# Kernel optimization log

Measured on AMD Instinct MI355X. Metric: run time of the kernel, lower is better.

The kernel has to match this reference:

```python
"""Conditioned hybrid decoder layer with parallel head groups (Hymba-style).

Per layer (pre-RMSNorm, adaLN shift/scale/gate from a per-sequence condition c):
  x += 1/2 * gate1 * SwiGLU_1(mod(norm(x)))                    (macaron half-step FFN)
  h  = mod(norm(x)); one input projection -> column groups for
       [SWA-GQA q | k | v | MLA q-latent | MLA kv-latent | MLA rope-key]
       group A: sliding-window (128) GQA with per-head sinks + shared T5 rel-pos bias
       group B: multi-head latent attention (low-rank q / kv, decoupled rotary key)
  x += gate2 * W_o [A_out ; B_out]                             (concat over head groups)
  x += 1/2 * gate3 * SwiGLU_2(mod(norm(x)))                    (macaron half-step FFN)
final RMSNorm.
Inputs: x (BATCH, SEQ, D_MODEL) f32, c (BATCH, D_MODEL) f32, weights.
Output: (BATCH, SEQ, D_MODEL).
"""
import math
import jax, jax.numpy as jnp
from jax import lax
import numpy as np

D_MODEL = 1024
BATCH = 8
SEQ = 2048
DEPTH = 1

EPS = 1e-6
D_FF = 2816
FFN_RES_WEIGHT = 0.5
N_MOD = 9

SWA_HEADS = 8
SWA_KV_HEADS = 2
SWA_HEAD_DIM = 64
SWA_GROUP = SWA_HEADS // SWA_KV_HEADS
WINDOW = 128

MLA_HEADS = 4
MLA_Q_RANK = 256
MLA_KV_RANK = 128
MLA_NOPE = 128
MLA_ROPE = 64
MLA_V = 128
ROPE_THETA = 10000.0
Q_BLOCK = 128

NUM_BUCKETS = 32
MAX_DISTANCE = 128

IN_SPLITS = (SWA_HEADS * SWA_HEAD_DIM, SWA_KV_HEADS * SWA_HEAD_DIM, SWA_KV_HEADS * SWA_HEAD_DIM,
             MLA_Q_RANK, MLA_KV_RANK, MLA_ROPE)
D_IN = sum(IN_SPLITS)
MIX_OUT = SWA_HEADS * SWA_HEAD_DIM + MLA_HEADS * MLA_V


def rms_norm(x, g):
    xf = x.astype(jnp.float32)
    y = xf * lax.rsqrt(jnp.mean(xf * xf, axis=-1, keepdims=True) + EPS)
    return (y * g.astype(jnp.float32)).astype(x.dtype)


def modulate(h, shift, scale):
    return h * (1 + scale[:, None, :]) + shift[:, None, :]


def swiglu(h, w_gate, w_up, w_down):
    return (jax.nn.silu(h @ w_gate) * (h @ w_up)) @ w_down


def t5_bucket(dist):
    """Causal T5 bucket of non-negative distance q_pos - k_pos."""
    max_exact = NUM_BUCKETS // 2
    n = jnp.maximum(dist, 0)
    nf = jnp.maximum(n, 1).astype(jnp.float32)
    large = max_exact + (jnp.log(nf / max_exact) / math.log(MAX_DISTANCE / max_exact)
                         * (NUM_BUCKETS - max_exact)).astype(jnp.int32)
    large = jnp.minimum(large, NUM_BUCKETS - 1)
    return jnp.where(n < max_exact, n, large)


def rope_tables(seq, dim):
    inv = ROPE_THETA ** (-jnp.arange(0, dim, 2, dtype=jnp.float32) / dim)
    ang = jnp.arange(seq, dtype=jnp.float32)[:, None] * inv[None, :]
    return jnp.cos(ang), jnp.sin(ang)


def apply_rope(x, cos, sin):
    c = cos[None, :, None, :].astype(x.dtype)
    s = sin[None, :, None, :].astype(x.dtype)
    x1, x2 = jnp.split(x, 2, axis=-1)
    return jnp.concatenate([x1 * c - x2 * s, x2 * c + x1 * s], axis=-1)


def sliding_window_gqa(q, k, v, sinks, rel_bias):
    """q: (B,S,HQ,Dh); k,v: (B,S,HKV,Dh); banded blocks of WINDOW queries x 2*WINDOW keys."""
    B, S = q.shape[0], q.shape[1]
    nb = S // WINDOW
    qb = q.reshape(B, nb, WINDOW, SWA_KV_HEADS, SWA_GROUP, SWA_HEAD_DIM)
    kb = k.reshape(B, nb, WINDOW, SWA_KV_HEADS, SWA_HEAD_DIM)
    vb = v.reshape(B, nb, WINDOW, SWA_KV_HEADS, SWA_HEAD_DIM)
    pad_k = jnp.zeros_like(kb[:, :1])
    kk = jnp.concatenate([jnp.concatenate([pad_k, kb[:, :-1]], axis=1), kb], axis=2)
    vv = jnp.concatenate([jnp.concatenate([jnp.zeros_like(vb[:, :1]), vb[:, :-1]], axis=1), vb], axis=2)

    s = jnp.einsum('bnqhgd,bnkhd->bnhgqk', qb, kk).astype(jnp.float32) * (SWA_HEAD_DIM ** -0.5)

    qi = jnp.arange(WINDOW)[:, None]
    kj = jnp.arange(2 * WINDOW)[None, :]
    dist = qi + WINDOW - kj
    band = (dist >= 0) & (dist < WINDOW)
    blk = jnp.arange(nb)[:, None]
    key_ok = (blk > 0) | (jnp.arange(2 * WINDOW)[None, :] >= WINDOW)
    valid = band[None, :, :] & key_ok[:, None, :]

    bias = rel_bias.astype(jnp.float32)[t5_bucket(dist)]
    bias = bias.transpose(2, 0, 1).reshape(SWA_KV_HEADS, SWA_GROUP, WINDOW, 2 * WINDOW)
    s = jnp.where(valid[None, :, None, None], s + bias[None, None], -jnp.inf)

    sink = jnp.broadcast_to(sinks.astype(jnp.float32).reshape(1, 1, SWA_KV_HEADS, SWA_GROUP, 1, 1),
                            s.shape[:-1] + (1,))
    p = jax.nn.softmax(jnp.concatenate([s, sink], axis=-1), axis=-1)[..., :-1]
    o = jnp.einsum('bnhgqk,bnkhd->bnqhgd', p.astype(vv.dtype), vv)
    return o.reshape(B, S, SWA_HEADS * SWA_HEAD_DIM)


def mla_attention(q_lat, kv_lat, k_rope, q_norm, kv_norm, w_uq, w_ukv):
    """q_lat: (B,S,Rq); kv_lat: (B,S,Rkv); k_rope: (B,S,ROPE) shared over heads."""
    B, S = q_lat.shape[0], q_lat.shape[1]
    cos, sin = rope_tables(S, MLA_ROPE)
    q = (rms_norm(q_lat, q_norm) @ w_uq).reshape(B, S, MLA_HEADS, MLA_NOPE + MLA_ROPE)
    q_nope, q_rope = q[..., :MLA_NOPE], apply_rope(q[..., MLA_NOPE:], cos, sin)
    kv = (rms_norm(kv_lat, kv_norm) @ w_ukv).reshape(B, S, MLA_HEADS, MLA_NOPE + MLA_V)
    k_nope, v = kv[..., :MLA_NOPE], kv[..., MLA_NOPE:]
    k_r = apply_rope(k_rope[:, :, None, :], cos, sin)[:, :, 0, :]
    scale = (MLA_NOPE + MLA_ROPE) ** -0.5

    nb = S // Q_BLOCK
    qn = q_nope.reshape(B, nb, Q_BLOCK, MLA_HEADS, MLA_NOPE).transpose(1, 0, 2, 3, 4)
    qr = q_rope.reshape(B, nb, Q_BLOCK, MLA_HEADS, MLA_ROPE).transpose(1, 0, 2, 3, 4)
    kpos = jnp.arange(S)

    def one_block(args):
        qn_b, qr_b, i = args
        s = (jnp.einsum('bqhd,bkhd->bhqk', qn_b, k_nope)
             + jnp.einsum('bqhd,bkd->bhqk', qr_b, k_r)).astype(jnp.float32) * scale
        qpos = i * Q_BLOCK + jnp.arange(Q_BLOCK)
        s = jnp.where(kpos[None, :] <= qpos[:, None], s, -jnp.inf)
        p = jax.nn.softmax(s, axis=-1).astype(v.dtype)
        return jnp.einsum('bhqk,bkhd->bqhd', p, v)

    o = lax.map(one_block, (qn, qr, jnp.arange(nb)))
    return o.transpose(1, 0, 2, 3, 4).reshape(B, S, MLA_HEADS * MLA_V)


def token_mixing(h, w_in, q_norm, kv_norm, w_uq, w_ukv, sinks, w_o, rel_bias):
    B, S = h.shape[0], h.shape[1]
    proj = h @ w_in
    idx = np.cumsum(IN_SPLITS)[:-1].tolist()
    q_a, k_a, v_a, q_lat, kv_lat, k_rope = jnp.split(proj, idx, axis=-1)
    out_a = sliding_window_gqa(q_a.reshape(B, S, SWA_HEADS, SWA_HEAD_DIM),
                               k_a.reshape(B, S, SWA_KV_HEADS, SWA_HEAD_DIM),
                               v_a.reshape(B, S, SWA_KV_HEADS, SWA_HEAD_DIM),
                               sinks, rel_bias)
    out_b = mla_attention(q_lat, kv_lat, k_rope, q_norm, kv_norm, w_uq, w_ukv)
    return jnp.concatenate([out_a, out_b], axis=-1) @ w_o


def setup_inputs(seed: int = 0) -> dict:
    key = jax.random.key(seed)
    ks = jax.random.split(key, 24)
    L, D = DEPTH, D_MODEL

    def w(k, shape, fan_in):
        return jax.random.normal(k, shape, jnp.float32) * fan_in ** -0.5

    def gain(k, shape):
        return 1.0 + 0.05 * jax.random.normal(k, shape, jnp.float32)

    return {
        "x": jax.random.normal(ks[0], (BATCH, SEQ, D), jnp.float32),
        "c": jax.random.normal(ks[1], (BATCH, D), jnp.float32),
        "w_mod": w(ks[2], (L, D, N_MOD * D), D) * 0.5,
        "b_mod": 0.02 * jax.random.normal(ks[3], (L, N_MOD * D), jnp.float32),
        "norm_ffn1": gain(ks[4], (L, D)),
        "ffn1_gate": w(ks[5], (L, D, D_FF), D),
        "ffn1_up": w(ks[6], (L, D, D_FF), D),
        "ffn1_down": w(ks[7], (L, D_FF, D), D_FF),
        "norm_mix": gain(ks[8], (L, D)),
        "w_in": w(ks[9], (L, D, D_IN), D),
        "q_norm": gain(ks[10], (L, MLA_Q_RANK)),
        "kv_norm": gain(ks[11], (L, MLA_KV_RANK)),
        "w_uq": w(ks[12], (L, MLA_Q_RANK, MLA_HEADS * (MLA_NOPE + MLA_ROPE)), MLA_Q_RANK),
        "w_ukv": w(ks[13], (L, MLA_KV_RANK, MLA_HEADS * (MLA_NOPE + MLA_V)), MLA_KV_RANK),
        "sinks": 0.5 * jax.random.normal(ks[14], (L, SWA_HEADS), jnp.float32),
        "w_o": w(ks[15], (L, MIX_OUT, D), MIX_OUT),
        "norm_ffn2": gain(ks[16], (L, D)),
        "ffn2_gate": w(ks[17], (L, D, D_FF), D),
        "ffn2_up": w(ks[18], (L, D, D_FF), D),
        "ffn2_down": w(ks[19], (L, D_FF, D), D_FF),
        "rel_bias": 0.5 * jax.random.normal(ks[20], (NUM_BUCKETS, SWA_HEADS), jnp.float32),
        "norm_final": gain(ks[21], (D,)),
    }


def reference(x, c, w_mod, b_mod, norm_ffn1, ffn1_gate, ffn1_up, ffn1_down, norm_mix, w_in,
              q_norm, kv_norm, w_uq, w_ukv, sinks, w_o, norm_ffn2, ffn2_gate, ffn2_up, ffn2_down,
              rel_bias, norm_final):
    c_act = jax.nn.silu(c)
    for l in range(DEPTH):
        mod = c_act @ w_mod[l] + b_mod[l]
        sh1, sc1, g1, sh2, sc2, g2, sh3, sc3, g3 = jnp.split(mod, N_MOD, axis=-1)

        h = modulate(rms_norm(x, norm_ffn1[l]), sh1, sc1)
        x = x + FFN_RES_WEIGHT * g1[:, None, :] * swiglu(h, ffn1_gate[l], ffn1_up[l], ffn1_down[l])

        h = modulate(rms_norm(x, norm_mix[l]), sh2, sc2)
        x = x + g2[:, None, :] * token_mixing(h, w_in[l], q_norm[l], kv_norm[l], w_uq[l], w_ukv[l],
                                              sinks[l], w_o[l], rel_bias)

        h = modulate(rms_norm(x, norm_ffn2[l]), sh3, sc3)
        x = x + FFN_RES_WEIGHT * g3[:, None, :] * swiglu(h, ffn2_gate[l], ffn2_up[l], ffn2_down[l])
    return rms_norm(x, norm_final)
```

## Files before the change

### kernel.hip

```cpp
#include <hip/hip_runtime.h>
#include <cstdio>
#include <cstdint>

namespace pg8 {
#define PG8_LAS __attribute__((address_space(3)))
typedef unsigned short bf16_t;
typedef short bf16x8 __attribute__((ext_vector_type(8)));
typedef float f32x4 __attribute__((ext_vector_type(4)));
typedef unsigned u32x4 __attribute__((ext_vector_type(4)));
constexpr int BM = 256, BK = 64, HALF = 128, HTB = HALF * BK * 2  , STAGE_BYTES = 8 * HTB, NXCD = 8, WGM = 8;

__host__ __device__ __forceinline__ int lds_byte(int r, int c) { const int st = (r >> 4) * 2 + (c >> 5), rr = r & 15, cc = c & 31, ob = rr * 64 + cc * 2; return st * 1024 + (ob ^ (((ob >> 9) & 1) << 5)); }
__host__ __device__ __forceinline__ void stage_rc(int b, int& R, int& C) { const int st = b / 1024, sb = b % 1024, swz = sb ^ (((sb >> 9) & 1) << 5); R = (st >> 1) * 16 + swz / 64; C = (st & 1) * 32 + (swz % 64) / 2; }
__host__ __device__ __forceinline__ int perm32(int rho) { const int n = rho >> 4, i = rho & 15; return 8 * (i >> 2) + 4 * n + (i & 3); }

struct Unit { int pm, pn; };
struct Gemm { const bf16_t* A; const bf16_t* Bt; int M, N, K, lda; };

struct StaticOrder {
    int nM, nN, nwg, G, c;
    __host__ __device__ void init(int M, int N, int G_, int c_) { nM = M / BM; nN = N / BM; nwg = nM * nN; G = G_; c = c_; }
    __host__ __device__ bool next(int i, Unit& u) const {
        const long L = (long)i * G + c; if (L >= nwg) return false;
        int wgid = (int)L; { const int q = nwg / NXCD, r = nwg % NXCD, xcd = wgid % NXCD, off = wgid / NXCD; wgid = (xcd < r ? xcd * (q + 1) : r * (q + 1) + (xcd - r) * q) + off; }
// ... 233 lines not shown
            PG8_BAR; PG8_WAIT_L(0); PG8_MMA(1, 0, At, B0); PG8_BAR; PG8_SCHED;
            PG8_STAGE(PG8_SB(0, 1), b2 + hstep, voffB);
            PG8_WAIT_V(6); PG8_BAR; PG8_MMA(1, 1, At, B1); PG8_BAR;
            PG8_LDB(B0, 1, 0); PG8_SCHED; PG8_LDA(At, 1, 0); PG8_STAGE(PG8_SA(0, 1), a2 + hstepA, voffA);
            PG8_WAIT_L(8); PG8_BAR; PG8_WAIT_L(0); PG8_MMA(0, 0, At, B0); PG8_BAR; PG8_SCHED;
            PG8_LDB(B1, 1, 1); PG8_STAGE(PG8_SB(1, 0), b3, voffB);
            PG8_BAR; PG8_WAIT_L(0); PG8_MMA(0, 1, At, B1); PG8_BAR;
            PG8_LDA(At, 1, 1); PG8_STAGE(PG8_SA(1, 0), a3, voffA);
            PG8_BAR; PG8_WAIT_L(0); PG8_MMA(1, 0, At, B0); PG8_BAR; PG8_SCHED;
            PG8_STAGE(PG8_SB(1, 1), b3 + hstep, voffB);
            PG8_WAIT_V(6); PG8_BAR; PG8_MMA(1, 1, At, B1); PG8_BAR;
            }
        }
        if constexpr (ALIGN_EPI) { if (wr == 0) PG8_BAR; }
        E(acc, cur, wr, wc, fr, fq); S.done(cur);
        if (!has_next) break;
#pragma unroll
        for (int a = 0; a < 2; ++a)
#pragma unroll
            for (int b = 0; b < 2; ++b)
#pragma unroll
                for (int m = 0; m < 4; ++m)
#pragma unroll
                    for (int n = 0; n < 2; ++n) acc[a][b][m][n] = (f32x4){0.f, 0.f, 0.f, 0.f};
        cur = nxt; cA = nA; cB = nB; ++ui;
        if constexpr (ALIGN_EPI) { if (wr == 1) PG8_BAR; }
    }
    PG8_WAIT_V(0);
    if constexpr (!ALIGN_EPI) { if (wr == 0) PG8_BAR; }
    PG8_BAR;
#undef PG8_SA
#undef PG8_SB
#undef PG8_STAGE
#undef PG8_LDA
#undef PG8_LDB
#undef PG8_MMA
#undef PG8_WAIT_V
#undef PG8_WAIT_L
#undef PG8_BAR
#undef PG8_SCHED
}
}

namespace att {
#define ATT_LAS __attribute__((address_space(3)))
typedef unsigned short bf16_t;
typedef short bf16x8 __attribute__((ext_vector_type(8)));
typedef short s16x4 __attribute__((ext_vector_type(4)));
typedef float f32x16 __attribute__((ext_vector_type(16)));
typedef unsigned u32x4 __attribute__((ext_vector_type(4)));
#define ATT_SBAR() __builtin_amdgcn_sched_barrier(0)
__device__ __forceinline__ int crow(int r, int hi) { return (r & 3) + 8 * (r >> 2) + 4 * hi; }
__device__ __forceinline__ unsigned cvtpk(float lo, float hi) { unsigned r; asm volatile("v_cvt_pk_bf16_f32 %0, %1, %2" : "=v"(r) : "v"(lo), "v"(hi)); return r; }
template <int D> __device__ __forceinline__ int kswz(int row, int chunk) { return row * (D * 2) + ((chunk * 16) ^ ((row & 7) << 4)); }
template <int NCB> __device__ __forceinline__ int v_st(int k, int c) { const int kk = (k & ~0xC) | ((k & 4) << 1) | ((k & 8) >> 1); return ((kk >> 3) * NCB + (c >> 5)) * 512 + ((kk & 7) * 32 + (c & 31)) * 2; }
__device__ __forceinline__ int v_rd_base(int lane) { return ((lane & 3) << 3) | (((lane >> 2) & 3) << 6) | (((lane >> 4) & 1) << 5) | (((lane >> 5) & 1) << 8); }

template <int DN, int DR, int DV, bool SWA>
struct Body {
    static constexpr int KN_B = 64 * DN * 2, KR_B = 64 * DR * 2, V_B = 64 * DV * 2, K_B = KN_B + KR_B, BUF_B = K_B + V_B;
    static constexpr int NCB = DV / 32, GS = NCB * 512;
    static constexpr int NQ = (DN + DR) / 16;
    static constexpr int NCH_KN = 64 * DN / 8 / 512, NCH_KR = (DR > 0) ? 1 : 0, NCH_V = 64 * DV / 8 / 512;
    static constexpr int OFF_SCR = 2 * BUF_B, OFF_BIAS = OFF_SCR + 8 * 256, LDS_TOTAL = OFF_BIAS + 384 * 4;
    static_assert(DR == 0 || DR == 64, "rope dims");

    struct Stage { bf16x8 kn[NCH_KN]; bf16x8 kr[NCH_KR ? NCH_KR : 1]; bf16x8 v[NCH_V]; };

    __device__ static __forceinline__ void stage_load(Stage& S, const bf16_t* KN, int knp, const bf16_t* KR, int krp, const bf16_t* V, int vp, int kb, int tid) {
#pragma unroll
        for (int i = 0; i < NCH_KN; ++i) { const int ci = tid + 512 * i, row = ci / (DN / 8), ch = ci % (DN / 8); S.kn[i] = *(const bf16x8*)(KN + (size_t)(kb + row) * knp + ch * 8); }
        if constexpr (DR > 0) { const int row = tid >> 3, ch = tid & 7; S.kr[0] = *(const bf16x8*)(KR + (size_t)(kb + row) * krp + ch * 8); }
#pragma unroll
        for (int i = 0; i < NCH_V; ++i) { const int ci = tid + 512 * i, row = ci / (DV / 8), ch = ci % (DV / 8); S.v[i] = *(const bf16x8*)(V + (size_t)(kb + row) * vp + ch * 8); }
    }
    __device__ static __forceinline__ void stage_write(const Stage& S, ATT_LAS char* lds, int cur, int tid) {
        ATT_LAS char* kbuf = lds + 2 * V_B + cur * K_B; ATT_LAS char* vbuf = lds + cur * V_B;
#pragma unroll
        for (int i = 0; i < NCH_KN; ++i) { const int ci = tid + 512 * i, row = ci / (DN / 8), ch = ci % (DN / 8); *(ATT_LAS bf16x8*)(kbuf + kswz<DN>(row, ch)) = S.kn[i]; }
        if constexpr (DR > 0) { const int row = tid >> 3, ch = tid & 7; *(ATT_LAS bf16x8*)(kbuf + KN_B + kswz<64>(row, ch)) = S.kr[0]; }
#pragma unroll
        for (int i = 0; i < NCH_V; ++i) { const int ci = tid + 512 * i, row = ci / (DV / 8), ch = ci % (DV / 8); *(ATT_LAS bf16x8*)(vbuf + v_st<NCB>(row, ch * 8)) = S.v[i]; }
    }
    template <int D> __device__ static __forceinline__ void qk_acc(f32x16& p0, f32x16& p1, const ATT_LAS char* Kt, int r32, int hi, const bf16x8* qr) {
        const ATT_LAS char* kb[4];
#pragma unroll
        for (int dd = 0; dd < 4; ++dd) kb[dd] = Kt + kswz<D>(r32, 2 * dd + hi);
#pragma unroll
        for (int d0 = 0; d0 < D / 16; ++d0) { const ATT_LAS char* a = kb[d0 & 3] + (d0 >> 2) * 128;
            const bf16x8 b0 = *(const ATT_LAS bf16x8*)a; const bf16x8 b1 = *(const ATT_LAS bf16x8*)(a + 32 * D * 2);
            p0 = __builtin_amdgcn_mfma_f32_32x32x16_bf16(b0, qr[d0], p0, 0, 0, 0);
            p1 = __builtin_amdgcn_mfma_f32_32x32x16_bf16(b1, qr[d0], p1, 0, 0, 0); }
    }
    template <int VOFF> __device__ static __forceinline__ void pv_tile(f32x16* o, int vaddr, bf16x8 pa0, bf16x8 pa1, bf16x8 pa2, bf16x8 pa3) {
#define ATT_TRRD(dst, off) asm volatile("ds_read_b64_tr_b16 %0, %1 offset:%2" : "=&v"(dst) : "v"(vaddr), "i"(off) : "memory")
#pragma unroll
        for (int d0 = 0; d0 < NCB; ++d0) { s16x4 l0, l1, l2, l3, h0, h1, h2, h3; const int b_ = VOFF + d0 * 512;
            ATT_TRRD(l0, b_); ATT_TRRD(h0, b_ + GS); ATT_TRRD(l1, b_ + 2 * GS); ATT_TRRD(h1, b_ + 3 * GS); ATT_TRRD(l2, b_ + 4 * GS); ATT_TRRD(h2, b_ + 5 * GS); ATT_TRRD(l3, b_ + 6 * GS); ATT_TRRD(h3, b_ + 7 * GS);
            asm volatile("s_waitcnt lgkmcnt(0)" ::: "memory"); ATT_SBAR();
            o[d0] = __builtin_amdgcn_mfma_f32_32x32x16_bf16(pa0, (bf16x8){l0[0], l0[1], l0[2], l0[3], h0[0], h0[1], h0[2], h0[3]}, o[d0], 0, 0, 0);
            o[d0] = __builtin_amdgcn_mfma_f32_32x32x16_bf16(pa1, (bf16x8){l1[0], l1[1], l1[2], l1[3], h1[0], h1[1], h1[2], h1[3]}, o[d0], 0, 0, 0);
            o[d0] = __builtin_amdgcn_mfma_f32_32x32x16_bf16(pa2, (bf16x8){l2[0], l2[1], l2[2], l2[3], h2[0], h2[1], h2[2], h2[3]}, o[d0], 0, 0, 0);
            o[d0] = __builtin_amdgcn_mfma_f32_32x32x16_bf16(pa3, (bf16x8){l3[0], l3[1], l3[2], l3[3], h3[0], h3[1], h3[2], h3[3]}, o[d0], 0, 0, 0); }
#undef ATT_TRRD
    }

    struct State { bf16x8 qr[NQ]; f32x16 o[NCB]; float m, l; };

    template <int CUR> __device__ static __forceinline__ void tile(State& st, ATT_LAS char* lds, int ldsaddr, int r32, int hi, int wid, int dq, unsigned W, bool needmask, float scl) {
        const ATT_LAS char* buf = lds + 2 * V_B + CUR * K_B;
        f32x16 p0 = {}, p1 = {};
        qk_acc<DN>(p0, p1, buf, r32, hi, st.qr);
        if constexpr (DR > 0) qk_acc<DR>(p0, p1, buf + KN_B, r32, hi, st.qr + DN / 16);
        if constexpr (SWA) {
            const ATT_LAS float* tl = (const ATT_LAS float*)(lds + OFF_BIAS) + (256 - dq);
#pragma unroll
            for (int r = 0; r < 16; ++r) { const int c = (r & 3) + 8 * (r >> 2); p0[r] = fmaf(p0[r], scl, tl[c]); p1[r] = fmaf(p1[r], scl, tl[c + 32]); }
        }
        if (needmask) { const float NEG = -__builtin_inff();
#pragma unroll
            for (int r = 0; r < 16; ++r) { const int c = (r & 3) + 8 * (r >> 2);
                if ((unsigned)(dq - c) >= W) p0[r] = NEG;
                if ((unsigned)(dq - c - 32) >= W) p1[r] = NEG; } }
        float pmax = p0[0];
#pragma unroll
        for (int r = 1; r < 16; ++r) pmax = fmaxf(pmax, p0[r]);
#pragma unroll
        for (int r = 0; r < 16; ++r) pmax = fmaxf(pmax, p1[r]);
        { auto rr = __builtin_amdgcn_permlane32_swap(__float_as_uint(pmax), __float_as_uint(pmax), false, false); pmax = fmaxf(__uint_as_float(rr[0]), __uint_as_float(rr[1])); }
        const float mn = fmaxf(st.m, pmax); const float alpha = __builtin_amdgcn_exp2f(st.m - mn); st.m = mn;
        float ps = 0.f;
#pragma unroll
        for (int r = 0; r < 16; ++r) { p0[r] = __builtin_amdgcn_exp2f(p0[r] - mn); p1[r] = __builtin_amdgcn_exp2f(p1[r] - mn); ps += p0[r] + p1[r]; }
        { auto rr = __builtin_amdgcn_permlane32_swap(__float_as_uint(ps), __float_as_uint(ps), false, false); ps = __uint_as_float(rr[0]) + __uint_as_float(rr[1]); }
        st.l = st.l * alpha + ps;
        bf16x8 pa0, pa1, pa2, pa3;
#define ATT_PK4(P, B_, OUT) do { unsigned a0 = cvtpk(P[B_ + 0], P[B_ + 1]), a1 = cvtpk(P[B_ + 2], P[B_ + 3]); unsigned b0 = cvtpk(P[B_ + 4], P[B_ + 5]), b1 = cvtpk(P[B_ + 6], P[B_ + 7]); \
        auto r0 = __builtin_amdgcn_permlane32_swap(a0, b0, false, false); auto r1 = __builtin_amdgcn_permlane32_swap(a1, b1, false, false); \
        u32x4 w = {r0[0], r1[0], r0[1], r1[1]}; OUT = *reinterpret_cast<bf16x8*>(&w); } while (0)
        ATT_PK4(p0, 0, pa0); ATT_PK4(p0, 8, pa1); ATT_PK4(p1, 0, pa2); ATT_PK4(p1, 8, pa3);
#undef ATT_PK4
        if (__any(alpha < 1.f)) { ATT_LAS float* al = (ATT_LAS float*)(lds + OFF_SCR) + wid * 64;
// ... 189 lines not shown
    asm volatile("s_waitcnt lgkmcnt(0)" ::: "memory");
}
struct RmId { __device__ __forceinline__ int operator()(int n) const { return n; } };
struct RmGU { int sel; __device__ __forceinline__ int operator()(int n) const { return (n >> 7) * 256 + sel * 128 + (n & 127); } };
struct RmIn { __device__ __forceinline__ int operator()(int n) const { if (n < 1152) return n; int i = n - 1152; if (i < 32) return 1152 + 8 * (i >> 2) + (i & 3); i -= 32; return 1152 + 8 * (i >> 2) + 4 + (i & 3); } };
struct RmUq { __device__ __forceinline__ int operator()(int n) const { const int h = n / 192, off = n % 192; if (off < 128) return n; int i = off - 128; int pos;
        if (i < 32) pos = 8 * (i >> 2) + (i & 3); else { i -= 32; pos = 8 * (i >> 2) + 4 + (i & 3); } return 192 * h + 128 + pos; } };

__device__ __forceinline__ int t5_bucket(int dist) {
    if (dist < 16) return dist;
    const float v = __logf((float)dist * (1.0f / 16.0f)) * (16.0f / 2.0794415416798357f);
    int b = 16 + (int)v; return b > 31 ? 31 : b;
}

__device__ __forceinline__ unsigned char* ld_ptr(LAS unsigned long long* ptab, int i) {
    const unsigned long long v = ptab[i];
    const unsigned lo = __builtin_amdgcn_readfirstlane((unsigned)v), hi = __builtin_amdgcn_readfirstlane((unsigned)(v >> 32));
    return (unsigned char*)(__attribute__((address_space(1))) unsigned char*)(uintptr_t)(((unsigned long long)hi << 32) | lo);
}
__device__ __forceinline__ void modnorm(const float* src, const float* gain, const float* MOD, int chunk, bf16* H, int gw, int NGW, int lane) {
    for (int r8 = gw; r8 < M / 8; r8 += NGW) {
        const int row0 = r8 * 8, b = row0 / SEQ;
        const float* shp = MOD + (size_t)b * (N_MOD * D_MODEL) + (size_t)chunk * D_MODEL; const float* scp = shp + D_MODEL;
        f32x4 gg[4], sh[4];
#pragma unroll
        for (int j = 0; j < 4; ++j) { const f32x4 g = ((const f32x4*)gain)[lane + 64 * j], sc = ((const f32x4*)scp)[lane + 64 * j]; gg[j] = g * (1.0f + sc); sh[j] = ((const f32x4*)shp)[lane + 64 * j]; }
        for (int rr = 0; rr < 8; ++rr) { const int row = row0 + rr;
            const f32x4* xr = (const f32x4*)(src + (size_t)row * D_MODEL) + lane;
            f32x4 v[4]; float s = 0.f;
#pragma unroll
            for (int j = 0; j < 4; ++j) { v[j] = xr[64 * j]; s += (v[j].x * v[j].x + v[j].y * v[j].y) + (v[j].z * v[j].z + v[j].w * v[j].w); }
            const float rstd = 1.0f / sqrtf(wave_sum(s) * (1.0f / D_MODEL) + EPS);
            unsigned long long* o8 = (unsigned long long*)(H + (size_t)row * D_MODEL) + lane;
#pragma unroll
            for (int j = 0; j < 4; ++j) { const f32x4 y = v[j] * rstd * gg[j] + sh[j];
                o8[64 * j] = (unsigned long long)pk2(y.x, y.y) | ((unsigned long long)pk2(y.z, y.w) << 32); } }
    }
}
__device__ __forceinline__ void biasgemv(const bf16* WT, int N, const float* MOD, int chunk, float* BIAS, int gw, int NGW, int lane) {
    float shv[8][16];
#pragma unroll
    for (int b = 0; b < 8; ++b)
#pragma unroll
        for (int c = 0; c < 2; ++c) { const float* sp = MOD + (size_t)b * (N_MOD * D_MODEL) + (size_t)chunk * D_MODEL + c * 512 + 8 * lane; const f32x4 a = *(const f32x4*)sp, d = *(const f32x4*)(sp + 4);
            shv[b][c * 8 + 0] = a[0]; shv[b][c * 8 + 1] = a[1]; shv[b][c * 8 + 2] = a[2]; shv[b][c * 8 + 3] = a[3]; shv[b][c * 8 + 4] = d[0]; shv[b][c * 8 + 5] = d[1]; shv[b][c * 8 + 6] = d[2]; shv[b][c * 8 + 7] = d[3]; }
    for (int n = gw; n < N; n += NGW) { const bf16* wr_ = WT + (size_t)n * D_MODEL + 8 * lane; const bf16x8 w0 = *(const bf16x8*)wr_, w1 = *(const bf16x8*)(wr_ + 512); float wf[16];
#pragma unroll
        for (int j = 0; j < 8; ++j) { wf[j] = bf2f((unsigned short)w0[j]); wf[8 + j] = bf2f((unsigned short)w1[j]); }
#pragma unroll
        for (int b = 0; b < 8; ++b) { float sacc = 0.f;
#pragma unroll
            for (int j = 0; j < 16; ++j) sacc = fmaf(wf[j], shv[b][j], sacc);
            sacc = wave_sum(sacc); if (lane == 0) BIAS[(size_t)b * N + n] = sacc; } }
}

__global__ void __launch_bounds__(NWAVES * 64, 2) fwd_kernel(Args args) {
    extern __shared__ __attribute__((aligned(16))) unsigned char lds_raw[];
    LAS unsigned char* lds = (LAS unsigned char*)lds_raw;
    const int tid = threadIdx.x, lane = tid & 63, wave = __builtin_amdgcn_readfirstlane(tid >> 6);
    const int G = gridDim.x, bx = blockIdx.x;
    const int vcu = (G % 8 == 0) ? (bx % 8) * (G / 8) + bx / 8 : bx;
    const int gw = vcu * NWAVES + wave, NGW = G * NWAVES;
    volatile LAS unsigned* MISC = (volatile LAS unsigned*)(lds + 131072 + 320);
    LAS unsigned long long* ptab = (LAS unsigned long long*)(lds + 131072 + 1024);
    for (int u = tid; u < (LDS_BYTES - 131072) / 4; u += NWAVES * 64) ((LAS unsigned*)(lds + 131072))[u] = 0u;
    __syncthreads();
    if (tid < 22) ptab[tid] = (unsigned long long)(uintptr_t)args.in[tid];
    if (tid == 22) ptab[22] = (unsigned long long)(uintptr_t)args.out;
    if (tid == 23) ptab[23] = (unsigned long long)(uintptr_t)args.ws;
    __syncthreads();
    XcdBarrier bar = xcd_barrier_post((unsigned*)(args.ws + WS_CTL) + 4096, MISC + 8);
#define LDP(i) ((const float*)ld_ptr(ptab, (i)))
#define WSP(T, off) ((T*)(ld_ptr(ptab, 23) + (off)))
#define XOUT ((float*)ld_ptr(ptab, 22))
#define RSL ((LAS float*)(lds + 131072 + 2048))
    const int lo = args.ph_lo, hi = args.ph_hi;
#ifndef PH_MASK
#define PH_MASK 0xFFFFFFFFu
#endif
#define IN(k) (((PH_MASK >> (k)) & 1u) && lo <= (k) && (k) < hi)
#ifndef PROBE_DBL
#define PROBE_DBL 0u
#endif
#ifndef PROBE_SYNCS
#define PROBE_SYNCS 0
#endif
#define PHASE(k) for (int rep_ = 0; rep_ < (IN(k) ? 1 + (int)((PROBE_DBL >> (k)) & 1u) : 0); ++rep_)
#define SEAM(k) do { if (IN(k) && IN((k) + 1)) xcd_barrier(bar); } while (0)

    PHASE(0) { const float* c_in = LDP(1); const float* w_mod = LDP(2); const float* b_mod = LDP(3); float* MOD = WSP(float, WS_MOD); float* ROPE = WSP(float, WS_ROPE); bf16* W1GU = WSP(bf16, WS_W1GU); bf16* W1D = WSP(bf16, WS_W1D); bf16* W2GU = WSP(bf16, WS_W2GU); bf16* W2D = WSP(bf16, WS_W2D); bf16* WIN = WSP(bf16, WS_WIN); bf16* WO = WSP(bf16, WS_WO); bf16* WUQ = WSP(bf16, WS_WUQ); bf16* WUKV = WSP(bf16, WS_WUKV);
        for (int u = bx; u < (N_MOD * D_MODEL) / 64; u += G) {
            LAS float* sact = (LAS float*)lds;
            LAS float* part = (LAS float*)(lds + 32768);
            for (int i = tid; i < BATCH * D_MODEL; i += NWAVES * 64) { const float v = c_in[i]; sact[i] = v / (1.0f + __expf(-v)); }
            __syncthreads();
            const int n = 64 * u + lane; float acc[8];
#pragma unroll
            for (int b = 0; b < 8; ++b) acc[b] = 0.f;
            const float* wp = w_mod + (size_t)(128 * wave) * (N_MOD * D_MODEL) + n;
#pragma unroll 8
            for (int k = 0; k < 128; ++k) { const float wv = wp[(size_t)k * (N_MOD * D_MODEL)];
#pragma unroll
                for (int b = 0; b < 8; ++b) acc[b] = fmaf(sact[b * 1024 + 128 * wave + k], wv, acc[b]); }
#pragma unroll
            for (int b = 0; b < 8; ++b) part[(wave * 8 + b) * 64 + lane] = acc[b];
            __syncthreads();
            { const int b = tid >> 6; float s = 0.f;
#pragma unroll
              for (int w = 0; w < 8; ++w) s += part[(w * 8 + b) * 64 + lane];
              MOD[(size_t)b * (N_MOD * D_MODEL) + n] = s + b_mod[n]; }
            __syncthreads();
        }
        for (int idx = bx * (NWAVES * 64) + tid; idx < SEQ * 32; idx += G * NWAVES * 64) { const int p = idx >> 5, i = idx & 31;
            const float inv = powf(10000.0f, -(float)(2 * i) / 64.0f); const float ang = (float)p * inv;
            ROPE[2 * idx] = cosf(ang); ROPE[2 * idx + 1] = sinf(ang); }
        LAS float* scr = (LAS float*)(lds + wave * 16384);
        constexpr int I_GU = (D_MODEL / 64) * (D_FF / 32), I_D = (D_FF / 64) * (D_MODEL / 32), I_IN = (D_MODEL / 64) * (D_IN / 32), I_O = (D_MODEL / 64) * (D_MODEL / 32),
                      I_UQ = (256 / 64) * (768 / 32), I_UKV = (128 / 64) * (1024 / 32);
        constexpr int NITEMS = 4 * I_GU + 2 * I_D + I_IN + I_O + I_UQ + I_UKV;
        for (int it = gw; it < NITEMS; it += NGW) {
            int r = it;
            if (r < I_GU) { transpose_item(LDP(5), D_MODEL, D_FF, W1GU, scr, r, lane, RmGU{0}); continue; } r -= I_GU;
            if (r < I_GU) { transpose_item(LDP(6), D_MODEL, D_FF, W1GU, scr, r, lane, RmGU{1}); continue; } r -= I_GU;
            if (r < I_GU) { transpose_item(LDP(17), D_MODEL, D_FF, W2GU, scr, r, lane, RmGU{0}); continue; } r -= I_GU;
            if (r < I_GU) { transpose_item(LDP(18), D_MODEL, D_FF, W2GU, scr, r, lane, RmGU{1}); continue; } r -= I_GU;
            if (r < I_D) { transpose_item(LDP(7), D_FF, D_MODEL, W1D, scr, r, lane, RmId{}); continue; } r -= I_D;
            if (r < I_D) { transpose_item(LDP(19), D_FF, D_MODEL, W2D, scr, r, lane, RmId{}); continue; } r -= I_D;
            if (r < I_IN) { transpose_item(LDP(9), D_MODEL, D_IN, WIN, scr, r, lane, RmIn{}); continue; } r -= I_IN;
            if (r < I_O) { transpose_item(LDP(15), D_MODEL, D_MODEL, WO, scr, r, lane, RmId{}); continue; } r -= I_O;
            if (r < I_UQ) { transpose_item(LDP(12), 256, 768, WUQ, scr, r, lane, RmUq{}, LDP(10)); continue; } r -= I_UQ;
            transpose_item(LDP(13), 128, 1024, WUKV, scr, r, lane, RmId{}, LDP(11));
        }
        for (int i = bx * (NWAVES * 64) + tid; i < (D_IN_PAD - D_IN) * D_MODEL / 8; i += G * NWAVES * 64) ((v4u*)(WIN + (size_t)D_IN * D_MODEL))[i] = (v4u){0u, 0u, 0u, 0u};
    }
    SEAM(0);
    for (int es_ = 0; es_ < PROBE_SYNCS; ++es_) xcd_barrier(bar);

    PHASE(1) { const float* x_in = LDP(0); const float* norm_ffn1 = LDP(4); float* MOD = WSP(float, WS_MOD); bf16* H = WSP(bf16, WS_H); bf16* WIN = WSP(bf16, WS_WIN); bf16* W2GU = WSP(bf16, WS_W2GU); float* BIAS2 = WSP(float, WS_BIAS2); float* BIAS3 = WSP(float, WS_BIAS3);
        modnorm(x_in, norm_ffn1, MOD, 0, H, gw, NGW, lane); biasgemv(WIN, D_IN_PAD, MOD, 3, BIAS2, gw, NGW, lane); biasgemv(W2GU, 2 * D_FF, MOD, 6, BIAS3, gw, NGW, lane); }
    SEAM(1);
    PHASE(2) { bf16* H = WSP(bf16, WS_H); bf16* W1GU = WSP(bf16, WS_W1GU); bf16* ACT = WSP(bf16, WS_ACT); pg8::Gemm g{H, W1GU, M, 2 * D_FF, D_MODEL, D_MODEL}; pg8::StaticOrder S; S.init(M, 2 * D_FF, G, bx); pg8::EpiSwiglu<false> E{ACT, nullptr, nullptr, RSL, D_FF};
        pg8::gemm_phase<pg8::EpiSwiglu<false>, pg8::StaticOrder, true, true>(lds, g, S, E); }
    SEAM(2);
    PHASE(3) { bf16* ACT = WSP(bf16, WS_ACT); bf16* W1D = WSP(bf16, WS_W1D); const float* x_in = LDP(0); float* X = XOUT; float* MOD = WSP(float, WS_MOD); const float* norm_mix = LDP(8); bf16* H = WSP(bf16, WS_H); float* STATX = WSP(float, WS_STATX); pg8::Gemm g{ACT, W1D, M, D_MODEL, D_FF, D_FF}; pg8::StaticOrder S; S.init(M, D_MODEL, G, bx);
        pg8::EpiResid<true> E{x_in, X, MOD + 2 * D_MODEL, norm_mix, MOD + 4 * D_MODEL, H, STATX, 0.5f};
        pg8::gemm_phase<pg8::EpiResid<true>, pg8::StaticOrder, true, true>(lds, g, S, E); }
    SEAM(3);
    PHASE(4) { bf16* H = WSP(bf16, WS_H); bf16* WIN = WSP(bf16, WS_WIN); bf16* PROJ = WSP(bf16, WS_PROJ); float* STATX = WSP(float, WS_STATX); float* BIAS2 = WSP(float, WS_BIAS2); float* STATQ = WSP(float, WS_STATQ); float* STATKV = WSP(float, WS_STATKV); bf16* KR = WSP(bf16, WS_KR); float* ROPE = WSP(float, WS_ROPE); pg8::Gemm g{H, WIN, M, D_IN_PAD, D_MODEL, D_MODEL}; pg8::StaticOrder S; S.init(M, D_IN_PAD, G, bx); pg8::EpiProj E{PROJ, STATX, BIAS2, STATQ, STATKV, KR, ROPE, RSL};
        pg8::gemm_phase<pg8::EpiProj, pg8::StaticOrder, true, true>(lds, g, S, E); }
    SEAM(4);
    PHASE(5) { bf16* PROJ = WSP(bf16, WS_PROJ); bf16* WUQ = WSP(bf16, WS_WUQ); bf16* Qb = WSP(bf16, WS_Q); float* ROPE = WSP(float, WS_ROPE); float* STATQ = WSP(float, WS_STATQ); bf16* WUKV = WSP(bf16, WS_WUKV); bf16* KV = WSP(bf16, WS_KV); float* STATKV = WSP(float, WS_STATKV);
        { pg8::Gemm g{PROJ + 768, WUQ, M, 768, 256, D_IN_PAD}; pg8::StaticOrder S; S.init(M, 768, G, bx); pg8::EpiQRope E{Qb, ROPE, STATQ, RSL, 768, 0.07216878364870322f * L2E};
          pg8::gemm_phase<pg8::EpiQRope, pg8::StaticOrder, true, true>(lds, g, S, E); }
        { pg8::Gemm g{PROJ + 1024, WUKV, M, 1024, 128, D_IN_PAD}; pg8::StaticOrder S; S.init(M, 1024, G, bx); pg8::EpiBf16<true> E{KV, STATKV, RSL, 1024, 1.0f / 128.0f};
          pg8::gemm_phase<pg8::EpiBf16<true>, pg8::StaticOrder, true, true>(lds, g, S, E); }
    }
    SEAM(5);
    PHASE(6) { bf16* Qb = WSP(bf16, WS_Q); bf16* KV = WSP(bf16, WS_KV); bf16* KR = WSP(bf16, WS_KR); bf16* MIX = WSP(bf16, WS_MIX); bf16* PROJ = WSP(bf16, WS_PROJ); const float* rel_bias = LDP(20); const float* sinks = LDP(14);
        LAS char* alds = (LAS char*)lds;
        {
            typedef att::Body<128, 64, 128, false> B;
            static_assert(B::LDS_TOTAL <= LDS_BYTES, "MLA LDS");
            for (int u = vcu; u < BATCH * 4 * 8; u += G) { const int bh = u >> 3, y = 7 - (u & 7), b = bh >> 2, h = bh & 3;
                const int r0 = (wave < 4) ? (128 * y + 32 * wave) : (128 * (15 - y) + 32 * (wave - 4));
                const size_t rb = (size_t)b * SEQ;
                B::unit(alds, Qb + (rb + r0) * 768 + 192 * h, 768, KV + rb * 1024 + 256 * h, 1024, KR + rb * 64, 64, KV + rb * 1024 + 256 * h + 128, 1024,
                        MIX + (rb + r0) * 1024 + 512 + 128 * h, 1024, r0, 0, 32 - 2 * y, 0x7fffffffu, 1.0f, 0.f); }
        }
        {
            typedef att::Body<64, 0, 64, true> B;
            static_assert(B::LDS_TOTAL <= LDS_BYTES, "SWA LDS");
            for (int u = vcu; u < BATCH * 8 * 8; u += G) { const int bh = u >> 3, qb = u & 7, b = bh >> 3, h = bh & 7, gkv = h >> 2;
                LAS float* tb = (LAS float*)(alds + B::OFF_BIAS);
                if (tid < 384) { const int dist = 256 - tid; tb[tid] = (dist >= 0 && dist < 128) ? rel_bias[t5_bucket(dist) * 8 + h] * L2E : 0.f; }
                const int r0 = 256 * qb + 32 * wave; const int kb0 = qb == 0 ? 0 : 256 * qb - 128; const int NT = (256 * qb + 256 - kb0) / 64;
                const size_t rb = (size_t)b * SEQ;
                B::unit(alds, PROJ + (rb + r0) * D_IN_PAD + 64 * h, D_IN_PAD, PROJ + rb * D_IN_PAD + 512 + 64 * gkv, D_IN_PAD, nullptr, 0, PROJ + rb * D_IN_PAD + 640 + 64 * gkv, D_IN_PAD,
                        MIX + (rb + r0) * 1024 + 64 * h, 1024, r0, kb0, NT, 128u, 0.125f * L2E, sinks[h] * L2E); }
        }
    }
    SEAM(6);
    PHASE(7) { bf16* MIX = WSP(bf16, WS_MIX); bf16* WO = WSP(bf16, WS_WO); float* X = XOUT; float* MOD = WSP(float, WS_MOD); const float* norm_ffn2 = LDP(16); bf16* H = WSP(bf16, WS_H); float* STATX = WSP(float, WS_STATX); pg8::Gemm g{MIX, WO, M, D_MODEL, D_MODEL, D_MODEL}; pg8::StaticOrder S; S.init(M, D_MODEL, G, bx);
        pg8::EpiResid<true> E{X, X, MOD + 5 * D_MODEL, norm_ffn2, MOD + 7 * D_MODEL, H, STATX, 1.0f};
        pg8::gemm_phase<pg8::EpiResid<true>, pg8::StaticOrder, true, true>(lds, g, S, E); }
    SEAM(7);
    PHASE(8) { bf16* H = WSP(bf16, WS_H); bf16* W2GU = WSP(bf16, WS_W2GU); bf16* ACT = WSP(bf16, WS_ACT); float* STATX = WSP(float, WS_STATX); float* BIAS3 = WSP(float, WS_BIAS3); pg8::Gemm g{H, W2GU, M, 2 * D_FF, D_MODEL, D_MODEL}; pg8::StaticOrder S; S.init(M, 2 * D_FF, G, bx); pg8::EpiSwiglu<true> E{ACT, STATX, BIAS3, RSL, D_FF};
        pg8::gemm_phase<pg8::EpiSwiglu<true>, pg8::StaticOrder, true, true>(lds, g, S, E); }
    SEAM(8);
    PHASE(9) { bf16* ACT = WSP(bf16, WS_ACT); bf16* W2D = WSP(bf16, WS_W2D); float* X = XOUT; float* MOD = WSP(float, WS_MOD); pg8::Gemm g{ACT, W2D, M, D_MODEL, D_FF, D_FF}; pg8::StaticOrder S; S.init(M, D_MODEL, G, bx);
        pg8::EpiResid<false> E{X, X, MOD + 8 * D_MODEL, nullptr, nullptr, nullptr, nullptr, 0.5f};
        pg8::gemm_phase<pg8::EpiResid<false>, pg8::StaticOrder, true, true>(lds, g, S, E); }
    SEAM(9);
    PHASE(10) { const float* norm_final = LDP(21); float* X = XOUT;
        f32x4 gg[4];
#pragma unroll
        for (int j = 0; j < 4; ++j) gg[j] = ((const f32x4*)norm_final)[lane + 64 * j];
        for (int row = gw; row < M; row += NGW) { f32x4* xr = (f32x4*)(X + (size_t)row * D_MODEL) + lane; f32x4 v[4]; float s = 0.f;
#pragma unroll
            for (int j = 0; j < 4; ++j) { v[j] = xr[64 * j]; s += (v[j].x * v[j].x + v[j].y * v[j].y) + (v[j].z * v[j].z + v[j].w * v[j].w); }
            const float rstd = 1.0f / sqrtf(wave_sum(s) * (1.0f / D_MODEL) + EPS);
#pragma unroll
            for (int j = 0; j < 4; ++j) xr[64 * j] = v[j] * rstd * gg[j]; }
    }
#undef IN
#undef SEAM
#undef PHASE
#undef LDP
#undef WSP
#undef XOUT
#undef RSL
}

constexpr int N_PHASES = 11;

extern "C" void kernel_launch(void* const* d_in, const int* in_sizes, int n_in, void* d_out, int out_size, void* d_ws, size_t ws_size, hipStream_t stream) {
    static int grid = 0;
    if (grid == 0) {
        if (n_in != 22 || out_size != M * D_MODEL || ws_size < WS_END) { fprintf(stderr, "kernel_launch: unexpected shapes (n_in %d out %d ws %zu)\n", n_in, out_size, ws_size); grid = -1; return; }
        int dev = 0, cus = 0, per_cu = 0;
        hipGetDevice(&dev); hipDeviceGetAttribute(&cus, hipDeviceAttributeMultiprocessorCount, dev);
        if (hipFuncSetAttribute((const void*)fwd_kernel, hipFuncAttributeMaxDynamicSharedMemorySize, LDS_BYTES) != hipSuccess) { fprintf(stderr, "kernel_launch: hipFuncSetAttribute failed\n"); grid = -1; return; }
        if (hipOccupancyMaxActiveBlocksPerMultiprocessor(&per_cu, (const void*)fwd_kernel, NWAVES * 64, LDS_BYTES) != hipSuccess || per_cu < 1) { fprintf(stderr, "kernel_launch: occupancy query says %d\n", per_cu); grid = -1; return; }
        grid = cus;
    }
// ... 10 lines not shown
```

Baseline: 919.8 us.

## Spread weight transposes into idle blocks of later GEMM phases and reswizzle K LDS

Phase 0 no longer transposes every weight up front. The transposes are split into three sets: the first runs in phase 1, and the other two run on blocks left idle by the tile remainder of the FFN1 gate/up GEMM and the input-projection GEMM. The bias GEMVs move along with them, and the RoPE table build moves to phase 1. Separately, the K-tile LDS swizzle changes (row&15 for D=128, (row>>1)&7 otherwise) to cut bank conflicts in the QK reads, and probe-only repeat loops are added around the attention units. The overlap relies on G==256 and spare blocks, and it risks imbalance if the idle blocks cannot finish their extra work before the seam barrier.

```diff
diff --git a/kernel.hip b/kernel.hip
--- a/kernel.hip
+++ b/kernel.hip
@@ -309,7 +309,7 @@
 #define ATT_SBAR() __builtin_amdgcn_sched_barrier(0)
 __device__ __forceinline__ int crow(int r, int hi) { return (r & 3) + 8 * (r >> 2) + 4 * hi; }
 __device__ __forceinline__ unsigned cvtpk(float lo, float hi) { unsigned r; asm volatile("v_cvt_pk_bf16_f32 %0, %1, %2" : "=v"(r) : "v"(lo), "v"(hi)); return r; }
-template <int D> __device__ __forceinline__ int kswz(int row, int chunk) { return row * (D * 2) + ((chunk * 16) ^ ((row & 7) << 4)); }
+template <int D> __device__ __forceinline__ int kswz(int row, int chunk) { return row * (D * 2) + ((chunk * 16) ^ ((D == 128 ? (row & 15) : ((row >> 1) & 7)) << 4)); }
 template <int NCB> __device__ __forceinline__ int v_st(int k, int c) { const int kk = (k & ~0xC) | ((k & 4) << 1) | ((k & 8) >> 1); return ((kk >> 3) * NCB + (c >> 5)) * 512 + ((kk & 7) * 32 + (c & 31)) * 2; }
 __device__ __forceinline__ int v_rd_base(int lane) { return ((lane & 3) << 3) | (((lane >> 2) & 3) << 6) | (((lane >> 4) & 1) << 5) | (((lane >> 5) & 1) << 8); }
 
@@ -340,11 +340,8 @@
         for (int i = 0; i < NCH_V; ++i) { const int ci = tid + 512 * i, row = ci / (DV / 8), ch = ci % (DV / 8); *(ATT_LAS bf16x8*)(vbuf + v_st<NCB>(row, ch * 8)) = S.v[i]; }
     }
     template <int D> __device__ static __forceinline__ void qk_acc(f32x16& p0, f32x16& p1, const ATT_LAS char* Kt, int r32, int hi, const bf16x8* qr) {
-        const ATT_LAS char* kb[4];
-#pragma unroll
-        for (int dd = 0; dd < 4; ++dd) kb[dd] = Kt + kswz<D>(r32, 2 * dd + hi);
-#pragma unroll
-        for (int d0 = 0; d0 < D / 16; ++d0) { const ATT_LAS char* a = kb[d0 & 3] + (d0 >> 2) * 128;
+#pragma unroll
+        for (int d0 = 0; d0 < D / 16; ++d0) { const ATT_LAS char* a = Kt + kswz<D>(r32, 2 * d0 + hi);
             const bf16x8 b0 = *(const ATT_LAS bf16x8*)a; const bf16x8 b1 = *(const ATT_LAS bf16x8*)(a + 32 * D * 2);
             p0 = __builtin_amdgcn_mfma_f32_32x32x16_bf16(b0, qr[d0], p0, 0, 0, 0);
             p1 = __builtin_amdgcn_mfma_f32_32x32x16_bf16(b1, qr[d0], p1, 0, 0, 0); }
@@ -640,6 +637,32 @@
 #pragma unroll
             for (int j = 0; j < 16; ++j) sacc = fmaf(wf[j], shv[b][j], sacc);
             sacc = wave_sum(sacc); if (lane == 0) BIAS[(size_t)b * N + n] = sacc; } }
+}
+
+template <int SET>
+__device__ __forceinline__ void transpose_set(LAS unsigned long long* ptab, LAS float* scr, int gwf, int NGWF, int lane) {
+#define LDPT(i) ((const float*)ld_ptr(ptab, (i)))
+#define WSPT(off) ((bf16*)(ld_ptr(ptab, 23) + (off)))
+    constexpr int I_GU = (D_MODEL / 64) * (D_FF / 32), I_D = (D_FF / 64) * (D_MODEL / 32), I_IN = (D_MODEL / 64) * (D_IN / 32), I_O = (D_MODEL / 64) * (D_MODEL / 32),
+                  I_UQ = (256 / 64) * (768 / 32), I_UKV = (128 / 64) * (1024 / 32);
+    if constexpr (SET == 1) {
+        for (int it = gwf; it < 2 * I_GU + I_IN; it += NGWF) { int r = it;
+            if (r < I_GU) { transpose_item(LDPT(5), D_MODEL, D_FF, WSPT(WS_W1GU), scr, r, lane, RmGU{0}); continue; } r -= I_GU;
+            if (r < I_GU) { transpose_item(LDPT(6), D_MODEL, D_FF, WSPT(WS_W1GU), scr, r, lane, RmGU{1}); continue; } r -= I_GU;
+            transpose_item(LDPT(9), D_MODEL, D_IN, WSPT(WS_WIN), scr, r, lane, RmIn{}); }
+    } else if constexpr (SET == 2) {
+        for (int it = gwf; it < I_D + I_O + I_UQ + I_UKV + 2 * I_GU; it += NGWF) { int r = it;
+            if (r < I_D) { transpose_item(LDPT(7), D_FF, D_MODEL, WSPT(WS_W1D), scr, r, lane, RmId{}); continue; } r -= I_D;
+            if (r < I_O) { transpose_item(LDPT(15), D_MODEL, D_MODEL, WSPT(WS_WO), scr, r, lane, RmId{}); continue; } r -= I_O;
+            if (r < I_UQ) { transpose_item(LDPT(12), 256, 768, WSPT(WS_WUQ), scr, r, lane, RmUq{}, LDPT(10)); continue; } r -= I_UQ;
+            if (r < I_UKV) { transpose_item(LDPT(13), 128, 1024, WSPT(WS_WUKV), scr, r, lane, RmId{}, LDPT(11)); continue; } r -= I_UKV;
+            if (r < I_GU) { transpose_item(LDPT(17), D_MODEL, D_FF, WSPT(WS_W2GU), scr, r, lane, RmGU{0}); continue; } r -= I_GU;
+            transpose_item(LDPT(18), D_MODEL, D_FF, WSPT(WS_W2GU), scr, r, lane, RmGU{1}); }
+    } else {
+        for (int it = gwf; it < I_D; it += NGWF) transpose_item(LDPT(19), D_FF, D_MODEL, WSPT(WS_W2D), scr, it, lane, RmId{});
+    }
+#undef LDPT
+#undef WSPT
 }
 
 __global__ void __launch_bounds__(NWAVES * 64, 2) fwd_kernel(Args args) {
@@ -676,7 +699,7 @@
 #define PHASE(k) for (int rep_ = 0; rep_ < (IN(k) ? 1 + (int)((PROBE_DBL >> (k)) & 1u) : 0); ++rep_)
 #define SEAM(k) do { if (IN(k) && IN((k) + 1)) xcd_barrier(bar); } while (0)
 
-    PHASE(0) { const float* c_in = LDP(1); const float* w_mod = LDP(2); const float* b_mod = LDP(3); float* MOD = WSP(float, WS_MOD); float* ROPE = WSP(float, WS_ROPE); bf16* W1GU = WSP(bf16, WS_W1GU); bf16* W1D = WSP(bf16, WS_W1D); bf16* W2GU = WSP(bf16, WS_W2GU); bf16* W2D = WSP(bf16, WS_W2D); bf16* WIN = WSP(bf16, WS_WIN); bf16* WO = WSP(bf16, WS_WO); bf16* WUQ = WSP(bf16, WS_WUQ); bf16* WUKV = WSP(bf16, WS_WUKV);
+    PHASE(0) { const float* c_in = LDP(1); const float* w_mod = LDP(2); const float* b_mod = LDP(3); float* MOD = WSP(float, WS_MOD);
         for (int u = bx; u < (N_MOD * D_MODEL) / 64; u += G) {
             LAS float* sact = (LAS float*)lds;
             LAS float* part = (LAS float*)(lds + 32768);
@@ -699,43 +722,35 @@
               MOD[(size_t)b * (N_MOD * D_MODEL) + n] = s + b_mod[n]; }
             __syncthreads();
         }
-        for (int idx = bx * (NWAVES * 64) + tid; idx < SEQ * 32; idx += G * NWAVES * 64) { const int p = idx >> 5, i = idx & 31;
-            const float inv = powf(10000.0f, -(float)(2 * i) / 64.0f); const float ang = (float)p * inv;
-            ROPE[2 * idx] = cosf(ang); ROPE[2 * idx + 1] = sinf(ang); }
-        LAS float* scr = (LAS float*)(lds + wave * 16384);
-        constexpr int I_GU = (D_MODEL / 64) * (D_FF / 32), I_D = (D_FF / 64) * (D_MODEL / 32), I_IN = (D_MODEL / 64) * (D_IN / 32), I_O = (D_MODEL / 64) * (D_MODEL / 32),
-                      I_UQ = (256 / 64) * (768 / 32), I_UKV = (128 / 64) * (1024 / 32);
-        constexpr int NITEMS = 4 * I_GU + 2 * I_D + I_IN + I_O + I_UQ + I_UKV;
-        for (int it = gw; it < NITEMS; it += NGW) {
-            int r = it;
-            if (r < I_GU) { transpose_item(LDP(5), D_MODEL, D_FF, W1GU, scr, r, lane, RmGU{0}); continue; } r -= I_GU;
-            if (r < I_GU) { transpose_item(LDP(6), D_MODEL, D_FF, W1GU, scr, r, lane, RmGU{1}); continue; } r -= I_GU;
-            if (r < I_GU) { transpose_item(LDP(17), D_MODEL, D_FF, W2GU, scr, r, lane, RmGU{0}); continue; } r -= I_GU;
-            if (r < I_GU) { transpose_item(LDP(18), D_MODEL, D_FF, W2GU, scr, r, lane, RmGU{1}); continue; } r -= I_GU;
-            if (r < I_D) { transpose_item(LDP(7), D_FF, D_MODEL, W1D, scr, r, lane, RmId{}); continue; } r -= I_D;
-            if (r < I_D) { transpose_item(LDP(19), D_FF, D_MODEL, W2D, scr, r, lane, RmId{}); continue; } r -= I_D;
-            if (r < I_IN) { transpose_item(LDP(9), D_MODEL, D_IN, WIN, scr, r, lane, RmIn{}); continue; } r -= I_IN;
-            if (r < I_O) { transpose_item(LDP(15), D_MODEL, D_MODEL, WO, scr, r, lane, RmId{}); continue; } r -= I_O;
-            if (r < I_UQ) { transpose_item(LDP(12), 256, 768, WUQ, scr, r, lane, RmUq{}, LDP(10)); continue; } r -= I_UQ;
-            transpose_item(LDP(13), 128, 1024, WUKV, scr, r, lane, RmId{}, LDP(11));
-        }
-        for (int i = bx * (NWAVES * 64) + tid; i < (D_IN_PAD - D_IN) * D_MODEL / 8; i += G * NWAVES * 64) ((v4u*)(WIN + (size_t)D_IN * D_MODEL))[i] = (v4u){0u, 0u, 0u, 0u};
     }
     SEAM(0);
     for (int es_ = 0; es_ < PROBE_SYNCS; ++es_) xcd_barrier(bar);
 
-    PHASE(1) { const float* x_in = LDP(0); const float* norm_ffn1 = LDP(4); float* MOD = WSP(float, WS_MOD); bf16* H = WSP(bf16, WS_H); bf16* WIN = WSP(bf16, WS_WIN); bf16* W2GU = WSP(bf16, WS_W2GU); float* BIAS2 = WSP(float, WS_BIAS2); float* BIAS3 = WSP(float, WS_BIAS3);
-        modnorm(x_in, norm_ffn1, MOD, 0, H, gw, NGW, lane); biasgemv(WIN, D_IN_PAD, MOD, 3, BIAS2, gw, NGW, lane); biasgemv(W2GU, 2 * D_FF, MOD, 6, BIAS3, gw, NGW, lane); }
+    PHASE(1) { const float* x_in = LDP(0); const float* norm_ffn1 = LDP(4); float* MOD = WSP(float, WS_MOD); bf16* H = WSP(bf16, WS_H); float* ROPE = WSP(float, WS_ROPE); bf16* WIN = WSP(bf16, WS_WIN);
+        transpose_set<1>(ptab, (LAS float*)(lds + wave * 16384), gw, NGW, lane);
+        for (int i = bx * (NWAVES * 64) + tid; i < (D_IN_PAD - D_IN) * D_MODEL / 8; i += G * NWAVES * 64) ((v4u*)(WIN + (size_t)D_IN * D_MODEL))[i] = (v4u){0u, 0u, 0u, 0u};
+        for (int idx = bx * (NWAVES * 64) + tid; idx < SEQ * 32; idx += G * NWAVES * 64) { const int p_ = idx >> 5, i = idx & 31;
+            const float inv = powf(10000.0f, -(float)(2 * i) / 64.0f); const float ang = (float)p_ * inv;
+            ROPE[2 * idx] = cosf(ang); ROPE[2 * idx + 1] = sinf(ang); }
+        modnorm(x_in, norm_ffn1, MOD, 0, H, gw, NGW, lane); }
     SEAM(1);
     PHASE(2) { bf16* H = WSP(bf16, WS_H); bf16* W1GU = WSP(bf16, WS_W1GU); bf16* ACT = WSP(bf16, WS_ACT); pg8::Gemm g{H, W1GU, M, 2 * D_FF, D_MODEL, D_MODEL}; pg8::StaticOrder S; S.init(M, 2 * D_FF, G, bx); pg8::EpiSwiglu<false> E{ACT, nullptr, nullptr, RSL, D_FF};
-        pg8::gemm_phase<pg8::EpiSwiglu<false>, pg8::StaticOrder, true, true>(lds, g, S, E); }
+        pg8::gemm_phase<pg8::EpiSwiglu<false>, pg8::StaticOrder, true, true>(lds, g, S, E);
+        { constexpr int REM = (64 * 22) % 256; if (G == 256 && bx >= REM) { const int gwf = (bx - REM) * NWAVES + wave, NGWF = (256 - REM) * NWAVES;
+            transpose_set<2>(ptab, (LAS float*)(lds + wave * 16384), gwf, NGWF, lane);
+            biasgemv(WSP(bf16, WS_WIN), D_IN_PAD, WSP(float, WS_MOD), 3, WSP(float, WS_BIAS2), gwf, NGWF, lane); }
+          else if (G != 256) { transpose_set<2>(ptab, (LAS float*)(lds + wave * 16384), gw, NGW, lane); biasgemv(WSP(bf16, WS_WIN), D_IN_PAD, WSP(float, WS_MOD), 3, WSP(float, WS_BIAS2), gw, NGW, lane); } } }
     SEAM(2);
     PHASE(3) { bf16* ACT = WSP(bf16, WS_ACT); bf16* W1D = WSP(bf16, WS_W1D); const float* x_in = LDP(0); float* X = XOUT; float* MOD = WSP(float, WS_MOD); const float* norm_mix = LDP(8); bf16* H = WSP(bf16, WS_H); float* STATX = WSP(float, WS_STATX); pg8::Gemm g{ACT, W1D, M, D_MODEL, D_FF, D_FF}; pg8::StaticOrder S; S.init(M, D_MODEL, G, bx);
         pg8::EpiResid<true> E{x_in, X, MOD + 2 * D_MODEL, norm_mix, MOD + 4 * D_MODEL, H, STATX, 0.5f};
         pg8::gemm_phase<pg8::EpiResid<true>, pg8::StaticOrder, true, true>(lds, g, S, E); }
     SEAM(3);
     PHASE(4) { bf16* H = WSP(bf16, WS_H); bf16* WIN = WSP(bf16, WS_WIN); bf16* PROJ = WSP(bf16, WS_PROJ); float* STATX = WSP(float, WS_STATX); float* BIAS2 = WSP(float, WS_BIAS2); float* STATQ = WSP(float, WS_STATQ); float* STATKV = WSP(float, WS_STATKV); bf16* KR = WSP(bf16, WS_KR); float* ROPE = WSP(float, WS_ROPE); pg8::Gemm g{H, WIN, M, D_IN_PAD, D_MODEL, D_MODEL}; pg8::StaticOrder S; S.init(M, D_IN_PAD, G, bx); pg8::EpiProj E{PROJ, STATX, BIAS2, STATQ, STATKV, KR, ROPE, RSL};
-        pg8::gemm_phase<pg8::EpiProj, pg8::StaticOrder, true, true>(lds, g, S, E); }
+        pg8::gemm_phase<pg8::EpiProj, pg8::StaticOrder, true, true>(lds, g, S, E);
+        { constexpr int REM = (64 * 5) % 256; if (G == 256 && bx >= REM) { const int gwf = (bx - REM) * NWAVES + wave, NGWF = (256 - REM) * NWAVES;
+            transpose_set<3>(ptab, (LAS float*)(lds + wave * 16384), gwf, NGWF, lane);
+            biasgemv(WSP(bf16, WS_W2GU), 2 * D_FF, WSP(float, WS_MOD), 6, WSP(float, WS_BIAS3), gwf, NGWF, lane); }
+          else if (G != 256) { transpose_set<3>(ptab, (LAS float*)(lds + wave * 16384), gw, NGW, lane); biasgemv(WSP(bf16, WS_W2GU), 2 * D_FF, WSP(float, WS_MOD), 6, WSP(float, WS_BIAS3), gw, NGW, lane); } } }
     SEAM(4);
     PHASE(5) { bf16* PROJ = WSP(bf16, WS_PROJ); bf16* WUQ = WSP(bf16, WS_WUQ); bf16* Qb = WSP(bf16, WS_Q); float* ROPE = WSP(float, WS_ROPE); float* STATQ = WSP(float, WS_STATQ); bf16* WUKV = WSP(bf16, WS_WUKV); bf16* KV = WSP(bf16, WS_KV); float* STATKV = WSP(float, WS_STATKV);
         { pg8::Gemm g{PROJ + 768, WUQ, M, 768, 256, D_IN_PAD}; pg8::StaticOrder S; S.init(M, 768, G, bx); pg8::EpiQRope E{Qb, ROPE, STATQ, RSL, 768, 0.07216878364870322f * L2E};
@@ -749,6 +764,7 @@
         {
             typedef att::Body<128, 64, 128, false> B;
             static_assert(B::LDS_TOTAL <= LDS_BYTES, "MLA LDS");
+            for (int rp_ = 0; rp_ < 1 + (int)((PROBE_DBL >> 16) & 1u); ++rp_)
             for (int u = vcu; u < BATCH * 4 * 8; u += G) { const int bh = u >> 3, y = 7 - (u & 7), b = bh >> 2, h = bh & 3;
                 const int r0 = (wave < 4) ? (128 * y + 32 * wave) : (128 * (15 - y) + 32 * (wave - 4));
                 const size_t rb = (size_t)b * SEQ;
@@ -758,6 +774,7 @@
         {
             typedef att::Body<64, 0, 64, true> B;
             static_assert(B::LDS_TOTAL <= LDS_BYTES, "SWA LDS");
+            for (int rp_ = 0; rp_ < 1 + (int)((PROBE_DBL >> 17) & 1u); ++rp_)
             for (int u = vcu; u < BATCH * 8 * 8; u += G) { const int bh = u >> 3, qb = u & 7, b = bh >> 3, h = bh & 7, gkv = h >> 2;
                 LAS float* tb = (LAS float*)(alds + B::OFF_BIAS);
                 if (tid < 384) { const int dist = 256 - tid; tb[tid] = (dist >= 0 && dist < 128) ? rel_bias[t5_bucket(dist) * 8 + h] * L2E : 0.f; }
```

Result: faster. 893.1 us (-2.9%).
